# Performance work log

Hardware: AMD Instinct MI355X
Metric: run time of the kernel (lower is better)

Reference implementation:

```python
"""One inference step (DEPTH layers) of a hybrid decoder with parallel head groups.

Per layer (pre-RMSNorm, plain residual adds):
  x = x + 1/2 * SwiGLU_1(RMSNorm(x))                         (macaron half-step FFN)
  h = RMSNorm(x); P = h @ w_in, columns split into
      [q (2H*Dh) | k (2H*Dh) | v (H*2Dh) | u (512) | g (512)]
  head group A: differential attention, H=4 heads, each with two softmax maps
      (q1,k1),(q2,k2) of dim Dh=64 and a value of width 2*Dh, causal, with a T5
      relative-position bias (32 log buckets, one table shared by all layers),
      out = (softmax1 - lambda*softmax2) V, per-head RMSNorm, scaled (1-lambda_init)
  head group B: chunked gMLP spatial gating, 4 channel groups of 128:
      u = gelu(u), v = RMSNorm_group(gelu(g)), s = u * (tril(W_s) v + b) within
      128-position chunks
  x = x + concat(A, B) @ w_out
  x = x + 1/2 * SwiGLU_2(RMSNorm(x))
Final RMSNorm.

Inputs:
  x_prompt (BATCH, SEQ, D_MODEL), positions 0..SEQ-1
  x_sample (DEC_BATCH, DEC_SEQ, D_MODEL), positions PAST_LEN..PAST_LEN+DEC_SEQ-1
  cache_k  (DEPTH, N_POOL, PAGE_SIZE, 2*N_HEADS_A, HEAD_DIM)   paged keys (both maps)
  cache_v  (DEPTH, N_POOL, PAGE_SIZE, N_HEADS_A, 2*HEAD_DIM)   paged values
  page_table (DEC_BATCH, PAST_LEN // PAGE_SIZE) int32
  weights (see setup_inputs)
Returns the tuple
  (y_prompt      (BATCH, SEQ, D_MODEL),
   y_sample      (DEC_BATCH, DEC_SEQ, D_MODEL),
   k_prompt      (DEPTH, BATCH, SEQ, 2*N_HEADS_A, HEAD_DIM),
   v_prompt      (DEPTH, BATCH, SEQ, N_HEADS_A, 2*HEAD_DIM),
   k_sample      (DEPTH, DEC_BATCH, DEC_SEQ, 2*N_HEADS_A, HEAD_DIM),
   v_sample      (DEPTH, DEC_BATCH, DEC_SEQ, N_HEADS_A, 2*HEAD_DIM),
   gmlp_v_sample (DEPTH, DEC_BATCH, DEC_SEQ, GMLP_WIDTH))
"""
import math
import jax, jax.numpy as jnp
from jax import lax

D_MODEL = 1024
BATCH = 2
SEQ = 8192
DEPTH = 1
DEC_BATCH = 32
DEC_SEQ = 8
PAST_LEN = 8192
PAGE_SIZE = 128

ATTN_WIDTH = D_MODEL // 2
HEAD_DIM = 64
N_HEADS_A = ATTN_WIDTH // (2 * HEAD_DIM)
N_MAPS = 2 * N_HEADS_A
GMLP_WIDTH = D_MODEL - ATTN_WIDTH
N_GROUPS_B = 4
GROUP_B = GMLP_WIDTH // N_GROUPS_B
CHUNK = 128
IN_WIDTH = 3 * ATTN_WIDTH + 2 * GMLP_WIDTH
D_FF = 2816
N_BUCKETS = 32
MAX_DISTANCE = 128
Q_BLOCK = 128
EPS = 1e-6
NEG = -1e30


def rmsnorm(x, g):
    xf = x.astype(jnp.float32)
    y = xf * lax.rsqrt(jnp.mean(xf * xf, axis=-1, keepdims=True) + EPS)
    return (y * g.astype(jnp.float32)).astype(x.dtype)


def swiglu(h, w_gu, w_down):
    gate, up = jnp.split(h @ w_gu, 2, axis=-1)
    return (jax.nn.silu(gate) * up) @ w_down


def rel_bucket(d):
    n = jnp.maximum(d, 0)
    max_exact = N_BUCKETS // 2
    nf = jnp.maximum(n, 1).astype(jnp.float32)
    large = max_exact + (jnp.log(nf / max_exact) / math.log(MAX_DISTANCE / max_exact)
                         * (N_BUCKETS - max_exact)).astype(jnp.int32)
    large = jnp.minimum(large, N_BUCKETS - 1)
    return jnp.where(n < max_exact, n, large)


def diff_attend(q, k, v, q_pos, k_pos, rel_table, lam):
    d = q_pos[:, None] - k_pos[None, :]
    bias = jnp.moveaxis(rel_table.astype(jnp.float32)[rel_bucket(d)], -1, 0)
    logits = jnp.einsum('bqmd,bkmd->bmqk', q.astype(jnp.float32), k.astype(jnp.float32))
    logits = logits * (HEAD_DIM ** -0.5) + bias
    logits = jnp.where(d >= 0, logits, NEG)
    p = jax.nn.softmax(logits, axis=-1)
    b, _, tq, tk = p.shape
    p = p.reshape(b, N_HEADS_A, 2, tq, tk)
    a = p[:, :, 0] - lam * p[:, :, 1]
    return jnp.einsum('bhqk,bkhe->bqhe', a.astype(v.dtype), v)


def chunk_spatial(v, w_s, b_s):
    b, t, _ = v.shape
    n_chunks = -(-t // CHUNK)
    pad = n_chunks * CHUNK - t
    vp = jnp.pad(v, ((0, 0), (0, pad), (0, 0))).reshape(b, n_chunks, CHUNK, N_GROUPS_B, GROUP_B)
    w = w_s * jnp.tril(jnp.ones((CHUNK, CHUNK), w_s.dtype))
    s = jnp.einsum('gij,bcjgd->bcigd', w, vp) + b_s.T[None, None, :, :, None]
    return s.reshape(b, n_chunks * CHUNK, GMLP_WIDTH)[:, :t]


def layer_forward(x, attend, lam, lam_init, nf1, wf1gu, wf1d, nm, w_in, subln, gnorm,
                  w_s, b_s, w_out, nf2, wf2gu, wf2d):
    b, t, _ = x.shape
    x = x + 0.5 * swiglu(rmsnorm(x, nf1), wf1gu, wf1d)
    h = rmsnorm(x, nm)
    q, k, v, u_pre, g_pre = jnp.split(
        h @ w_in, [ATTN_WIDTH, 2 * ATTN_WIDTH, 3 * ATTN_WIDTH, 3 * ATTN_WIDTH + GMLP_WIDTH], axis=-1)
    q = q.reshape(b, t, N_MAPS, HEAD_DIM)
    k = k.reshape(b, t, N_MAPS, HEAD_DIM)
    v = v.reshape(b, t, N_HEADS_A, 2 * HEAD_DIM)
    o = attend(q, k, v, lam)
    o = (rmsnorm(o, subln) * (1.0 - lam_init)).reshape(b, t, ATTN_WIDTH)
    u = jax.nn.gelu(u_pre)
    gv = rmsnorm(jax.nn.gelu(g_pre).reshape(b, t, N_GROUPS_B, GROUP_B),
                 gnorm.reshape(N_GROUPS_B, GROUP_B)).reshape(b, t, GMLP_WIDTH)
    s = u * chunk_spatial(gv, w_s, b_s)
    x = x + jnp.concatenate([o, s], axis=-1) @ w_out
    x = x + 0.5 * swiglu(rmsnorm(x, nf2), wf2gu, wf2d)
    return x, k, v, gv


def setup_inputs(seed: int = 0) -> dict:
    key = jax.random.key(seed)
    ks = jax.random.split(key, 26)
    f32 = jnp.float32
    n_pages = PAST_LEN // PAGE_SIZE
    n_used = DEC_BATCH * n_pages
    n_pool = (n_used * 5) // 4
    nrm = lambda k, shape, s: jax.random.normal(k, shape, f32) * s
    gain = lambda k, shape: 1.0 + 0.02 * jax.random.normal(k, shape, f32)
    page_table = jax.random.permutation(ks[0], n_pool)[:n_used].reshape(DEC_BATCH, n_pages).astype(jnp.int32)
    return {
        "x_prompt": nrm(ks[1], (BATCH, SEQ, D_MODEL), 1.0),
        "x_sample": nrm(ks[2], (DEC_BATCH, DEC_SEQ, D_MODEL), 1.0),
        "cache_k": nrm(ks[3], (DEPTH, n_pool, PAGE_SIZE, N_MAPS, HEAD_DIM), 1.0),
        "cache_v": nrm(ks[4], (DEPTH, n_pool, PAGE_SIZE, N_HEADS_A, 2 * HEAD_DIM), 1.0),
        "page_table": page_table,
        "rel_table": nrm(ks[5], (N_BUCKETS, N_MAPS), 0.5),
        "norm_ffn1": gain(ks[6], (DEPTH, D_MODEL)),
        "w_ffn1_gu": nrm(ks[7], (DEPTH, D_MODEL, 2 * D_FF), D_MODEL ** -0.5),
        "w_ffn1_down": nrm(ks[8], (DEPTH, D_FF, D_MODEL), D_FF ** -0.5),
        "norm_mix": gain(ks[9], (DEPTH, D_MODEL)),
        "w_in": nrm(ks[10], (DEPTH, D_MODEL, IN_WIDTH), D_MODEL ** -0.5),
        "lambda_q1": nrm(ks[11], (DEPTH, HEAD_DIM), 0.1),
        "lambda_k1": nrm(ks[12], (DEPTH, HEAD_DIM), 0.1),
        "lambda_q2": nrm(ks[13], (DEPTH, HEAD_DIM), 0.1),
        "lambda_k2": nrm(ks[14], (DEPTH, HEAD_DIM), 0.1),
        "subln": gain(ks[15], (DEPTH, 2 * HEAD_DIM)),
        "gmlp_norm": gain(ks[16], (DEPTH, GMLP_WIDTH)),
        "w_spatial": nrm(ks[17], (DEPTH, N_GROUPS_B, CHUNK, CHUNK), CHUNK ** -0.5),
        "b_spatial": gain(ks[18], (DEPTH, N_GROUPS_B, CHUNK)),
        "w_out": nrm(ks[19], (DEPTH, D_MODEL, D_MODEL), D_MODEL ** -0.5),
        "norm_ffn2": gain(ks[20], (DEPTH, D_MODEL)),
        "w_ffn2_gu": nrm(ks[21], (DEPTH, D_MODEL, 2 * D_FF), D_MODEL ** -0.5),
        "w_ffn2_down": nrm(ks[22], (DEPTH, D_FF, D_MODEL), D_FF ** -0.5),
        "norm_final": gain(ks[23], (D_MODEL,)),
    }


def reference(x_prompt, x_sample, cache_k, cache_v, page_table, rel_table, norm_ffn1, w_ffn1_gu,
              w_ffn1_down, norm_mix, w_in, lambda_q1, lambda_k1, lambda_q2, lambda_k2, subln,
              gmlp_norm, w_spatial, b_spatial, w_out, norm_ffn2, w_ffn2_gu, w_ffn2_down, norm_final):
    bs = x_sample.shape[0]
    t_p = x_prompt.shape[1]
    t_s = x_sample.shape[1]
    n_pages = page_table.shape[1]
    past_len = n_pages * cache_k.shape[2]
    pos_p = jnp.arange(t_p, dtype=jnp.int32)
    pos_s = past_len + jnp.arange(t_s, dtype=jnp.int32)
    kpos_s = jnp.arange(past_len + t_s, dtype=jnp.int32)

    def attend_prompt(q, k, v, lam):
        b = q.shape[0]
        nb = t_p // Q_BLOCK
        qb = jnp.moveaxis(q.reshape(b, nb, Q_BLOCK, N_MAPS, HEAD_DIM), 1, 0)
        pb = pos_p.reshape(nb, Q_BLOCK)
        ob = lax.map(lambda a: diff_attend(a[0], k, v, a[1], pos_p, rel_table, lam), (qb, pb))
        return jnp.moveaxis(ob, 0, 1).reshape(b, t_p, N_HEADS_A, 2 * HEAD_DIM)

    xp, xs = x_prompt, x_sample
    kp_l, vp_l, ks_l, vs_l, gs_l = [], [], [], [], []
    for l in range(DEPTH):
        lam_init = 0.8 - 0.6 * math.exp(-0.3 * l)
        lam = (jnp.exp(jnp.sum(lambda_q1[l].astype(jnp.float32) * lambda_k1[l].astype(jnp.float32)))
               - jnp.exp(jnp.sum(lambda_q2[l].astype(jnp.float32) * lambda_k2[l].astype(jnp.float32)))
               + lam_init)
        ck, cv = cache_k[l], cache_v[l]

        def attend_sample(q, k, v, lam, ck=ck, cv=cv):
            k_past = ck[page_table].reshape(bs, past_len, N_MAPS, HEAD_DIM).astype(k.dtype)
            v_past = cv[page_table].reshape(bs, past_len, N_HEADS_A, 2 * HEAD_DIM).astype(v.dtype)
            k_all = jnp.concatenate([k_past, k], axis=1)
            v_all = jnp.concatenate([v_past, v], axis=1)
            return diff_attend(q, k_all, v_all, pos_s, kpos_s, rel_table, lam)

        w = (norm_ffn1[l], w_ffn1_gu[l], w_ffn1_down[l], norm_mix[l], w_in[l], subln[l],
             gmlp_norm[l], w_spatial[l], b_spatial[l], w_out[l], norm_ffn2[l], w_ffn2_gu[l],
             w_ffn2_down[l])
        xp, kp, vp, _ = layer_forward(xp, attend_prompt, lam, lam_init, *w)
        xs, kn, vn, gn = layer_forward(xs, attend_sample, lam, lam_init, *w)
        kp_l.append(kp)
        vp_l.append(vp)
        ks_l.append(kn)
        vs_l.append(vn)
        gs_l.append(gn)

    y_prompt = rmsnorm(xp, norm_final)
    y_sample = rmsnorm(xs, norm_final)
    k_prompt = jnp.stack(kp_l)
    v_prompt = jnp.stack(vp_l)
    k_sample = jnp.stack(ks_l)
    v_sample = jnp.stack(vs_l)
    gmlp_v_sample = jnp.stack(gs_l)
    return (y_prompt, y_sample, k_prompt, v_prompt, k_sample, v_sample, gmlp_v_sample)
```

## Files before the change

### kernel.hip

```cpp
#include <hip/hip_runtime.h>
#include <cstdio>
#include <cstdint>

#define LAS __attribute__((address_space(3)))
#define GAS __attribute__((address_space(1)))
typedef unsigned short bf16_t;
typedef short bf16x8 __attribute__((ext_vector_type(8)));
typedef short s16x4 __attribute__((ext_vector_type(4)));
typedef float f32x2 __attribute__((ext_vector_type(2)));
typedef float f32x4 __attribute__((ext_vector_type(4)));
typedef float f32x16 __attribute__((ext_vector_type(16)));
typedef unsigned u32x2 __attribute__((ext_vector_type(2)));
typedef unsigned u32x4 __attribute__((ext_vector_type(4)));

constexpr int DM = 1024, SEQ = 8192, MP = 16384, MS = 256, MT = 16640, DFF = 2816, NGU = 5632, NIN = 2560, AW = 512;
constexpr int NPAGES = 64, PAGE = 128;
constexpr float EPS = 1e-6f, LOG2E = 1.4426950408889634f, C2 = 0.125f * 1.4426950408889634f;
constexpr float LAM_INIT = 0.2f;
constexpr int NWAVES = 8;
#ifndef MK_N_LAUNCHES
#define MK_N_LAUNCHES 1
#endif
constexpr int N_LAUNCHES = MK_N_LAUNCHES;
constexpr int PER_PHASE = 9;
// ... 242 lines not shown
#undef PG8_SA
#undef PG8_SB
#undef PG8_STAGE
#undef PG8_LDA
#undef PG8_LDB
#undef PG8_MMA
#undef PG8_WAIT_V
#undef PG8_WAIT_L
#undef PG8_BAR
#undef PG8_SCHED
}
}

#define XB_TMO      128
#define XB_XCNT(j)  (256  + 64 * (j))
#define XB_XSUB(j)  (1280 + 64 * (j))
#define XB_XGEN(j)  (2304 + 64 * (j))
#define XB_TOP      3328
#define XB_TOPGEN   3392
#define XCD_BAR_WORDS 3456
#define XB_SPIN_CAP (1u << 18)
__device__ __forceinline__ unsigned xb_ld(unsigned* p)              { return __hip_atomic_load(p, __ATOMIC_RELAXED, __HIP_MEMORY_SCOPE_AGENT); }
__device__ __forceinline__ unsigned xb_add(unsigned* p, unsigned v) { return __hip_atomic_fetch_add(p, v, __ATOMIC_RELAXED, __HIP_MEMORY_SCOPE_AGENT); }
__device__ __forceinline__ unsigned xb_xcc_id() { return (unsigned)__builtin_amdgcn_s_getreg((3 << 11) | 20) & 0xFu; }
#define XB_SPIN(cond, bar) do { unsigned _sp = 0; while (cond) { __builtin_amdgcn_s_sleep(1); \
    if ((++_sp & 255u) == 0u) { if (xb_ld(&(bar)[XB_TMO])) break; if (_sp > XB_SPIN_CAP) { atomicAdd(&(bar)[XB_TMO], 1u); break; } } } } while (0)
struct XcdBarrier { unsigned* bar; unsigned x; volatile LAS unsigned* st; };
__device__ __forceinline__ XcdBarrier xcd_barrier_post(unsigned* bar, volatile LAS unsigned* st) {
    XcdBarrier b; b.bar = bar; b.x = xb_xcc_id(); b.st = st;
    if (threadIdx.x == 0) (void)xb_add(&bar[XB_XCNT(b.x)], 1u);
    return b;
}
__device__ __forceinline__ void xcd_barrier_complete(unsigned* bar, unsigned x, unsigned& nloc, unsigned& nx) {
    const unsigned G = gridDim.x * gridDim.y * gridDim.z;
    unsigned sum, cnt, mine, sp = 0u;
    for (;;) {
        sum = 0u; cnt = 0u; mine = 0u;
#pragma unroll
        for (unsigned j = 0; j < 16; ++j) { const unsigned c = xb_ld(&bar[XB_XCNT(j)]); sum += c; cnt += (c > 0u) ? 1u : 0u; mine = (j == x) ? c : mine; }
        if (sum == G) break;
        __builtin_amdgcn_s_sleep(1);
        if ((++sp & 255u) == 0u) { if (xb_ld(&bar[XB_TMO])) break; if (sp > XB_SPIN_CAP) { atomicAdd(&bar[XB_TMO], 1u); break; } }
    }
    nloc = mine > 0u ? mine : 1u; nx = cnt > 0u ? cnt : 1u;
}
__device__ __forceinline__ void xcd_barrier(const XcdBarrier& b) {
    asm volatile("s_waitcnt vmcnt(0)" ::: "memory");
    __syncthreads();
    if (threadIdx.x == 0) {
        unsigned* bar = b.bar;
        __builtin_amdgcn_s_waitcnt(0);
        unsigned nloc = b.st[0], nx = b.st[1];
        if (nloc == 0u) { xcd_barrier_complete(bar, b.x, nloc, nx); b.st[0] = nloc; b.st[1] = nx; }
        const unsigned old = xb_add(&bar[XB_XSUB(b.x)], 1u);
        const unsigned gen = old / nloc;
        if (old + 1u == (gen + 1u) * nloc) {
            __builtin_amdgcn_fence(__ATOMIC_RELEASE, "agent");
            asm volatile("s_waitcnt vmcnt(0)" ::: "memory");
            const unsigned og = xb_add(&bar[XB_TOP], 1u);
            const unsigned tg = og / nx;
            if (og + 1u == (tg + 1u) * nx) xb_add(&bar[XB_TOPGEN], 1u);
            else XB_SPIN(xb_ld(&bar[XB_TOPGEN]) == tg, bar);
            __builtin_amdgcn_fence(__ATOMIC_ACQUIRE, "agent");
            xb_add(&bar[XB_XGEN(b.x)], 1u);
            asm volatile("s_waitcnt vmcnt(0)" ::: "memory");
        } else {
            XB_SPIN(xb_ld(&bar[XB_XGEN(b.x)]) == gen, bar);
            __builtin_amdgcn_fence(__ATOMIC_ACQUIRE, "agent");
            asm volatile("s_waitcnt vmcnt(0)" ::: "memory");
        }
    }
    __syncthreads();
}

struct Args { const float* in[24]; const int* page_table; float* out; unsigned char* ws; int ph_lo, ph_hi, li, pad; };
enum { I_XP = 0, I_XS, I_CK, I_CV, I_PT, I_REL, I_NF1, I_WGU1, I_WD1, I_NM, I_WIN, I_LQ1, I_LK1, I_LQ2, I_LK2, I_SUBLN, I_GNORM, I_WS, I_BS, I_WOUT, I_NF2, I_WGU2, I_WD2, I_NFIN };

struct Frame {
    LAS unsigned char* lds; volatile LAS unsigned* MISC; unsigned* ctl;
    int tid, lane, wave, vcu, G;
    unsigned char* ws; float* out;
};

__device__ __forceinline__ void p0_transpose_item(const float* W, int K, int N, bf16_t* WT, int drow0, int k0, int n0, const float* gain, LAS float* scr, int lane) {
    const int rr = lane >> 3, c4 = 4 * (lane & 7);
    f32x4 v[8]; float g[8];
#pragma unroll
    for (int i = 0; i < 8; ++i) { const int kk = 8 * i + rr; v[i] = *(const f32x4*)(W + (size_t)(k0 + kk) * N + n0 + c4); g[i] = gain ? gain[k0 + kk] : 1.f; }
#pragma unroll
    for (int i = 0; i < 8; ++i) { const int kk = 8 * i + rr;
#pragma unroll
        for (int j = 0; j < 4; ++j) scr[kk * 33 + c4 + j] = v[i][j] * g[i]; }
    LDS_WAIT(); asm volatile("" ::: "memory");
    const int c = lane & 7;
#pragma unroll
    for (int j = 0; j < 4; ++j) { const int n = (lane >> 3) + 8 * j; const LAS float* s = scr + (8 * c) * 33 + n;
        u32x4 o; o.x = cvt_pk_bf16(s[0 * 33], s[1 * 33]); o.y = cvt_pk_bf16(s[2 * 33], s[3 * 33]); o.z = cvt_pk_bf16(s[4 * 33], s[5 * 33]); o.w = cvt_pk_bf16(s[6 * 33], s[7 * 33]);
        *(u32x4*)(WT + (size_t)(drow0 + n) * K + k0 + 8 * c) = o; }
    LDS_WAIT(); asm volatile("" ::: "memory");
}
__device__ __forceinline__ int gu_drow(int n0) { return (n0 < DFF) ? ((n0 >> 7) * 256 + (n0 & 127)) : (((n0 - DFF) >> 7) * 256 + 128 + ((n0 - DFF) & 127)); }

__device__ __forceinline__ void p0_prologue(Frame& F, const Args& a) {
    LAS float* scr = (LAS float*)(F.lds + F.wave * 16384);
    const int gw = F.vcu * NWAVES + F.wave, NGW = F.G * NWAVES;
    constexpr int I_GU = (DM / 64) * (NGU / 32), I_DN = (DFF / 64) * (DM / 32), I_IN = (DM / 64) * (NIN / 32), I_OUT = (DM / 64) * (DM / 32);
    constexpr int NITEMS = 2 * I_GU + 2 * I_DN + I_IN + I_OUT;
    for (int it = gw; it < NITEMS; it += NGW) {
        int r = it;
        if (r < I_GU) { const int nb = NGU / 32, k0 = 64 * (r / nb), n0 = 32 * (r % nb); p0_transpose_item(a.in[I_WGU1], DM, NGU, (bf16_t*)(F.ws + WS_WGU1), gu_drow(n0), k0, n0, a.in[I_NF1], scr, F.lane); continue; } r -= I_GU;
        if (r < I_GU) { const int nb = NGU / 32, k0 = 64 * (r / nb), n0 = 32 * (r % nb); p0_transpose_item(a.in[I_WGU2], DM, NGU, (bf16_t*)(F.ws + WS_WGU2), gu_drow(n0), k0, n0, a.in[I_NF2], scr, F.lane); continue; } r -= I_GU;
        if (r < I_DN) { const int nb = DM / 32, k0 = 64 * (r / nb), n0 = 32 * (r % nb); p0_transpose_item(a.in[I_WD1], DFF, DM, (bf16_t*)(F.ws + WS_WD1), n0, k0, n0, nullptr, scr, F.lane); continue; } r -= I_DN;
        if (r < I_DN) { const int nb = DM / 32, k0 = 64 * (r / nb), n0 = 32 * (r % nb); p0_transpose_item(a.in[I_WD2], DFF, DM, (bf16_t*)(F.ws + WS_WD2), n0, k0, n0, nullptr, scr, F.lane); continue; } r -= I_DN;
        if (r < I_IN) { const int nb = NIN / 32, k0 = 64 * (r / nb), n0 = 32 * (r % nb); p0_transpose_item(a.in[I_WIN], DM, NIN, (bf16_t*)(F.ws + WS_WIN), n0, k0, n0, a.in[I_NM], scr, F.lane); continue; } r -= I_IN;
        { const int nb = DM / 32, k0 = 64 * (r / nb), n0 = 32 * (r % nb); p0_transpose_item(a.in[I_WOUT], DM, DM, (bf16_t*)(F.ws + WS_WOUT), n0, k0, n0, nullptr, scr, F.lane); }
    }
    bf16_t* XB = (bf16_t*)(F.ws + WS_XB); float* SSQ = (float*)(F.ws + WS_SSQ);
    for (int m0 = gw; m0 < MT; m0 += 2 * NGW) {
        const int m1 = (m0 + NGW < MT) ? m0 + NGW : m0;
        const float* xr0 = (m0 < MP) ? a.in[I_XP] + (size_t)m0 * DM : a.in[I_XS] + (size_t)(m0 - MP) * DM;
        const float* xr1 = (m1 < MP) ? a.in[I_XP] + (size_t)m1 * DM : a.in[I_XS] + (size_t)(m1 - MP) * DM;
        f32x4 v0[4], v1[4]; float s0 = 0.f, s1 = 0.f;
#pragma unroll
        for (int j = 0; j < 4; ++j) { v0[j] = ((const f32x4*)xr0)[F.lane + 64 * j]; v1[j] = ((const f32x4*)xr1)[F.lane + 64 * j]; }
#pragma unroll
        for (int j = 0; j < 4; ++j) { s0 += (v0[j].x * v0[j].x + v0[j].y * v0[j].y) + (v0[j].z * v0[j].z + v0[j].w * v0[j].w); s1 += (v1[j].x * v1[j].x + v1[j].y * v1[j].y) + (v1[j].z * v1[j].z + v1[j].w * v1[j].w); }
#pragma unroll
        for (int o = 1; o < 64; o <<= 1) { s0 += __shfl_xor(s0, o); s1 += __shfl_xor(s1, o); }
        u32x2* o0 = (u32x2*)(XB + (size_t)m0 * DM) + F.lane; u32x2* o1 = (u32x2*)(XB + (size_t)m1 * DM) + F.lane;
#pragma unroll
        for (int j = 0; j < 4; ++j) { u32x2 w; w.x = cvt_pk_bf16(v0[j].x, v0[j].y); w.y = cvt_pk_bf16(v0[j].z, v0[j].w); o0[64 * j] = w;
                                      u32x2 w1; w1.x = cvt_pk_bf16(v1[j].x, v1[j].y); w1.y = cvt_pk_bf16(v1[j].z, v1[j].w); o1[64 * j] = w1; }
        if (F.lane < 16) { SSQ[(size_t)m0 * 16 + F.lane] = (F.lane == 0) ? s0 : 0.f; SSQ[(size_t)m1 * 16 + F.lane] = (F.lane == 0) ? s1 : 0.f; }
    }
    const int gt = F.vcu * 512 + F.tid, NGT = F.G * 512;
    bf16_t* WT = (bf16_t*)(F.ws + WS_WTRIL);
    for (int e = gt; e < 4 * 128 * 128; e += NGT) { const int i = (e >> 7) & 127, j = e & 127; const float w = (j <= i) ? a.in[I_WS][e] : 0.f; WT[e] = (bf16_t)(cvt_pk_bf16(w, 0.f) & 0xffffu); }
    float* BT = (float*)(F.ws + WS_BTAB);
    for (int e = gt; e < 8 * 128; e += NGT) { const int m = e >> 7, d = e & 127; int bk;
        if (d < 16) bk = d; else { bk = 16 + (int)(__logf((float)d * (1.f / 16.f)) / 2.0794415416798357f * 16.f); if (bk > 31) bk = 31; }
        BT[e] = a.in[I_REL][bk * 8 + m] * LOG2E; }
}

template <class Sched> __device__ __forceinline__ void rstab_fill(Frame& F, const Sched& S) {
    LAS float* rstab = (LAS float*)(F.lds + RSTAB_OFF); const float* SSQ = (const float*)(F.ws + WS_SSQ);
    pg8::Unit u;
    for (int i = 0; i < 6 && S.next(i, u); ++i) {
        if ((i & 1) == (F.tid >> 8)) { const int r = F.tid & 255; const f32x4* p = (const f32x4*)(SSQ + (size_t)(u.pm * 256 + r) * 16);
            const f32x4 a = p[0], b = p[1], c = p[2], d = p[3]; const f32x4 s = (a + b) + (c + d);
            rstab[i * 256 + r] = __builtin_amdgcn_rsqf(((s[0] + s[1]) + (s[2] + s[3])) * (1.f / DM) + EPS); }
    }
    __syncthreads();
}

template <int MODE> __device__ __forceinline__ void mini_gemm_resid(Frame& F, const bf16_t* A, const bf16_t* Bt, int K, const float* xold, int xoff, float* xnew, bf16_t* xb, float alpha) {
    LAS float* red = (LAS float*)F.lds;
    LAS float* ssr = (LAS float*)(F.lds + 32768);
    float* SSQ = (float*)(F.ws + WS_SSQ);
    const int fr = F.lane & 15, fq = F.lane >> 4, kw = K / 8;
    for (int t = F.vcu; t < 256; t += F.G) {
        const int rb = t >> 4, cb = t & 15;
        f32x4 acc[4];
#pragma unroll
        for (int n = 0; n < 4; ++n) acc[n] = (f32x4){0.f, 0.f, 0.f, 0.f};
        const bf16_t* ap = A + (size_t)(MP + 16 * rb + fr) * K + F.wave * kw + 8 * fq;
        const bf16_t* bp = Bt + (size_t)(64 * cb + fr) * K + F.wave * kw + 8 * fq;
        for (int s = 0; s < kw; s += 32) {
            const bf16x8 af = *(const bf16x8*)(ap + s);
#pragma unroll
            for (int n = 0; n < 4; ++n) { const bf16x8 bf = *(const bf16x8*)(bp + (size_t)16 * n * K + s); acc[n] = __builtin_amdgcn_mfma_f32_16x16x32_bf16(bf, af, acc[n], 0, 0, 0); }
        }
#pragma unroll
        for (int n = 0; n < 4; ++n) *(LAS f32x4*)(red + (F.wave * 64 + F.lane) * 16 + n * 4) = acc[n];
        __syncthreads();
        const int e = 2 * F.wave;
        f32x2 sum = (f32x2){0.f, 0.f};
#pragma unroll
        for (int w = 0; w < 8; ++w) { const f32x2 p = *(const LAS f32x2*)(red + (w * 64 + F.lane) * 16 + e); sum += p; }
        const int row = MP + 16 * rb + fr, col = 64 * cb + 16 * (e >> 2) + 4 * fq + (e & 3);
        const size_t off = (size_t)row * DM + col;
        f32x2 xo;
        if (MODE == 0) xo = *(const f32x2*)(xold + off - (size_t)xoff * DM);
        else { const unsigned w = *(const unsigned*)(xb + off); xo = (f32x2){__uint_as_float(w << 16), __uint_as_float(w & 0xffff0000u)}; }
        const f32x2 xn = xo + sum * alpha;
        if (MODE == 2) *(f32x2*)(xnew + off) = xn; else *(unsigned*)(xb + off) = cvt_pk_bf16(xn[0], xn[1]);
        float ss = xn[0] * xn[0] + xn[1] * xn[1]; ss += __shfl_xor(ss, 16); ss += __shfl_xor(ss, 32);
        if (fq == 0) ssr[F.wave * 16 + fr] = ss;
        __syncthreads();
        if (F.tid < 16) { float s = 0.f;
#pragma unroll
            for (int w = 0; w < 8; ++w) s += ssr[w * 16 + F.tid];
            SSQ[(size_t)(MP + 16 * rb + F.tid) * 16 + cb] = s; }
        __syncthreads();
    }
}

namespace att {
typedef LAS const char* lds_cptr;
typedef short v4i16_t __attribute__((ext_vector_type(4)));
__device__ __forceinline__ int crow(int r, int hi) { return (r & 3) + 8 * (r >> 2) + 4 * hi; }
__device__ __forceinline__ void glds16(const void* gsrc, unsigned lds_dst) { unsigned keep;
    asm volatile("s_mov_b32 %0, m0\n\ts_mov_b32 m0, %2\n\ts_nop 0\n\tglobal_load_lds_dwordx4 %1, off\n\ts_mov_b32 m0, %0" : "=&s"(keep) : "v"(gsrc), "s"(lds_dst) : "memory"); }
__device__ __forceinline__ s16x4 vtr(lds_cptr p) { return __builtin_bit_cast(s16x4, __builtin_amdgcn_ds_read_tr16_b64_v4i16((LAS v4i16_t*)p)); }
#define MX3(a, b, c) __builtin_fmaxf(__builtin_fmaxf((a), (b)), (c))
__device__ __forceinline__ float rowmax32(const f32x16& p0, const f32x16& p1) {
    float a = MX3(p0[0], p0[1], p1[0]), b = MX3(p0[2], p0[3], p1[1]); a = MX3(a, p1[2], p1[3]);
#pragma unroll
    for (int r = 4; r < 16; r += 4) { a = MX3(a, p0[r], p0[r + 1]); b = MX3(b, p0[r + 2], p0[r + 3]); a = MX3(a, p1[r], p1[r + 1]); b = MX3(b, p1[r + 2], p1[r + 3]); }
    const float m = __builtin_fmaxf(a, b);
    return __builtin_fmaxf(m, __shfl_xor(m, 32));
}
#define WAIT_BAR(N) asm volatile("s_waitcnt vmcnt(" #N ") lgkmcnt(0)\n\ts_barrier" ::: "memory")
constexpr int BUFB = 32768, NBUF = 3;
constexpr int L_WSF = 98304, L_LINV = 98304 + 2048, L_BTAB = 98304 + 4096, L_MISC = 98304 + 8192;
constexpr float THR = 6.0f;

__device__ __forceinline__ void attn_unit(int b, int h, int qb, const bf16_t* Qb, const bf16_t* Kb, const bf16_t* Vb, bf16_t* MIX, const float* subln, float lam, LAS unsigned char* lds) {
    const int tid = threadIdx.x, lane = tid & 63, r32 = lane & 31, hi = lane >> 5; const int wid = __builtin_amdgcn_readfirstlane(tid >> 6);
    const int mi = wid >> 2, sub = wid & 3;
    const int q0 = qb * 128, qw = q0 + 32 * sub, NT = (q0 + 128) / 64;
    const size_t rowbase = (size_t)b * SEQ;
    const unsigned lds0 = (unsigned)(uintptr_t)lds;
    const bf16_t* ksrc0 = Kb + (rowbase + lane) * AW + (2 * h) * 64 + wid * 8;
    const bf16_t* ksrc1 = ksrc0 + 64;
    const bf16_t* vsrc0 = Vb + (rowbase + 16 * (wid & 3) + (lane >> 2)) * AW + h * 128 + (wid >> 2) * 32 + (lane & 3) * 8;
    const bf16_t* vsrc1 = vsrc0 + 64;
#define DMA_TILE(t, boff) do { const size_t go_ = (size_t)(t) * 64 * AW; const unsigned bo_ = lds0 + (boff) + wid * 1024; \
        glds16(ksrc0 + go_, (unsigned)__builtin_amdgcn_readfirstlane(bo_)); glds16(ksrc1 + go_, (unsigned)__builtin_amdgcn_readfirstlane(bo_ + 8192)); \
        glds16(vsrc0 + go_, (unsigned)__builtin_amdgcn_readfirstlane(bo_ + 16384)); glds16(vsrc1 + go_, (unsigned)__builtin_amdgcn_readfirstlane(bo_ + 16384 + 8192)); } while (0)
    DMA_TILE(0, 0); DMA_TILE(1, BUFB);
    bf16x8 qr[4];
    { const bf16_t* Qw = Qb + (rowbase + qw + r32) * AW + (2 * h + mi) * 64 + hi * 8;
#pragma unroll
      for (int d0 = 0; d0 < 4; ++d0) qr[d0] = *(const bf16x8*)(Qw + d0 * 16); }
    LAS float* wsf = (LAS float*)(lds + L_WSF) + wid * 64;
    const LAS float* bt = (const LAS float*)(lds + L_BTAB) + (2 * h + mi) * 128;
    const float b31 = bt[127];
    float mhat = -INFINITY, l_reg = 0.f;
    f32x16 o[4];
#pragma unroll
    for (int d = 0; d < 4; ++d) o[d] = f32x16{};
    const lds_cptr kp0 = (lds_cptr)lds + mi * 8192 + hi * 1024 + r32 * 16;
    const lds_cptr vp0 = (lds_cptr)lds + 16384 + ((lane >> 4) & 1) * 32 + (lane & 3) * 8 + (4 * hi + ((lane & 15) >> 2)) * 64;
    int sl = 0, sl2 = 2 * BUFB;
#pragma unroll 1
    for (int t = 0; t < NT; ++t) {
        if (t + 1 < NT) WAIT_BAR(4); else WAIT_BAR(0);
        if (t + 2 < NT) DMA_TILE(t + 2, sl2);
        const int k0 = 64 * t;
        if (k0 <= qw + 31) {
            f32x16 p0 = f32x16{}, p1 = f32x16{};
#pragma unroll
            for (int d0 = 0; d0 < 4; ++d0) {
                const bf16x8 k0f = *(const LAS bf16x8*)(kp0 + sl + d0 * 2048), k1f = *(const LAS bf16x8*)(kp0 + sl + d0 * 2048 + 512);
                p0 = __builtin_amdgcn_mfma_f32_32x32x16_bf16(k0f, qr[d0], p0, 0, 0, 0); p1 = __builtin_amdgcn_mfma_f32_32x32x16_bf16(k1f, qr[d0], p1, 0, 0, 0);
            }
            float cadd = b31;
            if (k0 + 63 > qw - 113) {
                cadd = 0.f; const int dq = qw + r32 - k0 - 4 * hi;
#pragma unroll
                for (int r = 0; r < 16; ++r) { const int d0_ = dq - ((r & 3) + 8 * (r >> 2)), d1_ = d0_ - 32;
                    p0[r] = (d0_ < 0) ? -INFINITY : p0[r] + bt[d0_ > 127 ? 127 : d0_];
                    p1[r] = (d1_ < 0) ? -INFINITY : p1[r] + bt[d1_ > 127 ? 127 : d1_]; }
            }
            const float rm = rowmax32(p0, p1) + cadd;
            if (__any(rm > mhat + THR)) {
                const float mnew = __builtin_fmaxf(mhat, rm); const float f = __builtin_amdgcn_exp2f(mhat - mnew); mhat = mnew; l_reg *= f;
                if (hi == 0) wsf[r32] = f;
                LDS_WAIT();
#pragma unroll
                for (int r = 0; r < 16; ++r) { const float fr_ = wsf[crow(r, hi)];
#pragma unroll
                    for (int d = 0; d < 4; ++d) o[d][r] *= fr_; }
            }
            const float nm = cadd - mhat; float sacc = 0.f;
#pragma unroll
            for (int r = 0; r < 16; ++r) { p0[r] = __builtin_amdgcn_exp2f(p0[r] + nm); p1[r] = __builtin_amdgcn_exp2f(p1[r] + nm); sacc += p0[r] + p1[r]; }
            l_reg += sacc;
            u32x4 pw[4];
#pragma unroll
            for (int j = 0; j < 4; ++j) { pw[0][j] = cvt_pk_bf16(p0[2 * j], p0[2 * j + 1]); pw[1][j] = cvt_pk_bf16(p0[8 + 2 * j], p0[8 + 2 * j + 1]);
                                          pw[2][j] = cvt_pk_bf16(p1[2 * j], p1[2 * j + 1]); pw[3][j] = cvt_pk_bf16(p1[8 + 2 * j], p1[8 + 2 * j + 1]); }
#pragma unroll
            for (int ks = 0; ks < 4; ++ks)
#pragma unroll
                for (int d = 0; d < 4; ++d) {
                    const s16x4 lo = vtr(vp0 + sl + d * 4096 + ks * 1024), hh = vtr(vp0 + sl + d * 4096 + ks * 1024 + 512);
                    const bf16x8 vf = (bf16x8){lo[0], lo[1], lo[2], lo[3], hh[0], hh[1], hh[2], hh[3]};
                    o[d] = __builtin_amdgcn_mfma_f32_32x32x16_bf16(__builtin_bit_cast(bf16x8, pw[ks]), vf, o[d], 0, 0, 0);
                }
        }
        sl = (sl == 2 * BUFB) ? 0 : sl + BUFB; sl2 = (sl2 == 2 * BUFB) ? 0 : sl2 + BUFB;
    }
    l_reg += __shfl_xor(l_reg, 32);
    WAIT_BAR(0);
    int hiF = hi, r32F = r32; asm volatile("" : "+v"(hiF), "+v"(r32F));
    LAS float* linv = (LAS float*)(lds + L_LINV);
    if (hiF == 0) linv[(mi * 4 + sub) * 32 + r32F] = l_reg;
    LAS float* stg = (LAS float*)lds + sub * 4096 + hiF * 512 + r32F;
    if (mi == 1) {
#pragma unroll
        for (int r = 0; r < 16; ++r)
#pragma unroll
            for (int d = 0; d < 4; ++d) stg[crow(r, 0) * 128 + d * 32] = o[d][r];
    }
    WAIT_BAR(0);
    if (mi == 0) {
        float sg[4];
#pragma unroll
        for (int d = 0; d < 4; ++d) sg[d] = subln[d * 32 + r32F] * (1.f - LAM_INIT);
        bf16_t* dst = MIX + (rowbase + qw + 4 * hiF) * DM + h * 128 + r32F;
        const LAS float* lv = linv + sub * 32 + 4 * hiF;
#pragma unroll
        for (int r = 0; r < 16; ++r) { const int row = crow(r, 0);
            const float a = __builtin_amdgcn_rcpf(lv[row]), bq = lam * __builtin_amdgcn_rcpf(lv[128 + row]);
            float v[4]; float ss = 0.f;
#pragma unroll
            for (int d = 0; d < 4; ++d) { v[d] = o[d][r] * a - bq * stg[row * 128 + d * 32]; ss += v[d] * v[d]; }
            ss += __shfl_xor(ss, 1); ss += __shfl_xor(ss, 2); ss += __shfl_xor(ss, 4); ss += __shfl_xor(ss, 8); ss += __shfl_xor(ss, 16);
            const float sc = __builtin_amdgcn_rsqf(ss * (1.f / 128.f) + EPS);
#pragma unroll
            for (int d = 0; d < 4; ++d) dst[(size_t)row * DM + d * 32] = (bf16_t)(cvt_pk_bf16(v[d] * sc * sg[d], 0.f) & 0xffffu);
        }
    }
    WAIT_BAR(0);
#undef DMA_TILE
}

__device__ __forceinline__ void spatial_unit(int c, int g, const bf16_t* GVb, const bf16_t* Ub, const bf16_t* WT, const float* bs, bf16_t* MIX, LAS unsigned char* lds) {
    const int tid = threadIdx.x, lane = tid & 63, r32 = lane & 31, hi = lane >> 5; const int wid = __builtin_amdgcn_readfirstlane(tid >> 6);
    const int ib = wid & 3, chh = wid >> 2;
    const unsigned lds0 = (unsigned)(uintptr_t)lds;
    const size_t row0 = (size_t)c * 128;
    VM_WAIT();
#pragma unroll
    for (int j = 0; j < 4; ++j) { const int p = wid + 8 * j, jt = p >> 4, db = (p >> 2) & 3, kg = p & 3;
        const bf16_t* src = GVb + (row0 + 64 * jt + 16 * kg + (lane >> 2)) * AW + g * 128 + db * 32 + (lane & 3) * 8;
        glds16(src, (unsigned)__builtin_amdgcn_readfirstlane(lds0 + jt * 16384 + (db * 4 + kg) * 1024)); }
    f32x16 o[2]; o[0] = f32x16{}; o[1] = f32x16{};
    const bf16_t* wrow = WT + ((size_t)g * 128 + 32 * ib + r32) * 128 + 4 * hi;
    WAIT_BAR(0);
    const lds_cptr vp0 = (lds_cptr)lds + ((lane >> 4) & 1) * 32 + (lane & 3) * 8 + (4 * hi + ((lane & 15) >> 2)) * 64;
#pragma unroll 1
    for (int ks = 0; ks < 2 * ib + 2; ++ks) {
        const u32x2 a0 = *(const u32x2*)(wrow + 16 * ks), a1 = *(const u32x2*)(wrow + 16 * ks + 8);
        const u32x4 aw = (u32x4){a0.x, a0.y, a1.x, a1.y};
        const int jt = ks >> 2, kk = ks & 3;
#pragma unroll
        for (int d = 0; d < 2; ++d) { const int db = 2 * chh + d;
            const s16x4 lo = vtr(vp0 + jt * 16384 + db * 4096 + kk * 1024), hh = vtr(vp0 + jt * 16384 + db * 4096 + kk * 1024 + 512);
            const bf16x8 vf = (bf16x8){lo[0], lo[1], lo[2], lo[3], hh[0], hh[1], hh[2], hh[3]};
            o[d] = __builtin_amdgcn_mfma_f32_32x32x16_bf16(__builtin_bit_cast(bf16x8, aw), vf, o[d], 0, 0, 0); }
    }
    int hiF = hi, r32F = r32; asm volatile("" : "+v"(hiF), "+v"(r32F));
#pragma unroll
    for (int r = 0; r < 16; ++r) { const int i = 32 * ib + crow(r, 0) + 4 * hiF; const float bi = bs[g * 128 + i];
#pragma unroll
        for (int d = 0; d < 2; ++d) { const int ch = g * 128 + (2 * chh + d) * 32 + r32F;
            const float uu = bf2f(Ub[(row0 + i) * AW + ch]);
            MIX[(row0 + i) * DM + 512 + ch] = (bf16_t)(cvt_pk_bf16(uu * (o[d][r] + bi), 0.f) & 0xffffu); } }
    WAIT_BAR(0);
}

__device__ __forceinline__ void sample_unit(int b, int h, const float* ck, const float* cv, const int* pt, const bf16_t* Qb, const bf16_t* Kb, const bf16_t* Vb, const bf16_t* Ub,
                                            const float* gs, const float* wsp, const float* bsp, bf16_t* MIX, const float* subln, float lam, LAS unsigned char* lds) {
    int tid = threadIdx.x; const int wid = __builtin_amdgcn_readfirstlane(tid >> 6);
    asm volatile("" : "+v"(tid));
    const int lane = tid & 63, fr = lane & 15, fq = lane >> 4;
    LAS float* P = (LAS float*)(lds + wid * 4096);
    LAS float* Fv = P + 512;
    const LAS float* btl = (const LAS float*)(lds + L_BTAB);
    LAS float* part = (LAS float*)(lds + 32768);
    bf16x8 qf[2][2];
#pragma unroll
    for (int mi = 0; mi < 2; ++mi)
#pragma unroll
// ... 250 lines not shown
```

Baseline: 1.320 ms.

## Software-pipeline attention QK with softmax/PV and prefetch prologue loads

The attention inner loop moves from a 3-slot to a 4-slot LDS ring, keeping three K/V tiles in flight. The QK^T MFMAs for the next tile are issued inside the current tile's softmax and PV step, so matrix-core work overlaps with the exp and max math. The prologue's weight-transpose and x-to-bf16 conversion loops are also software-pipelined, loading the next item before storing the current one. In exchange, register pressure rises, the per-tile causal skip check is dropped, and the loop is unrolled by two, which assumes an even tile count.

```diff
diff --git a/kernel.hip b/kernel.hip
--- a/kernel.hip
+++ b/kernel.hip
@@ -348,11 +348,15 @@
     unsigned char* ws; float* out;
 };
 
-__device__ __forceinline__ void p0_transpose_item(const float* W, int K, int N, bf16_t* WT, int drow0, int k0, int n0, const float* gain, LAS float* scr, int lane) {
+struct TItem { const float* W; const float* gain; bf16_t* WT; int K, N, drow0, k0, n0; };
+__device__ __forceinline__ int gu_drow(int n0) { return (n0 < DFF) ? ((n0 >> 7) * 256 + (n0 & 127)) : (((n0 - DFF) >> 7) * 256 + 128 + ((n0 - DFF) & 127)); }
+__device__ __forceinline__ void p0_item_load(const TItem& t, int lane, f32x4 (&v)[8], float (&g)[8]) {
     const int rr = lane >> 3, c4 = 4 * (lane & 7);
-    f32x4 v[8]; float g[8];
-#pragma unroll
-    for (int i = 0; i < 8; ++i) { const int kk = 8 * i + rr; v[i] = *(const f32x4*)(W + (size_t)(k0 + kk) * N + n0 + c4); g[i] = gain ? gain[k0 + kk] : 1.f; }
+#pragma unroll
+    for (int i = 0; i < 8; ++i) { const int kk = 8 * i + rr; v[i] = *(const f32x4*)(t.W + (size_t)(t.k0 + kk) * t.N + t.n0 + c4); g[i] = t.gain ? t.gain[t.k0 + kk] : 1.f; }
+}
+__device__ __forceinline__ void p0_item_store(const TItem& t, int lane, const f32x4 (&v)[8], const float (&g)[8], LAS float* scr) {
+    const int rr = lane >> 3, c4 = 4 * (lane & 7);
 #pragma unroll
     for (int i = 0; i < 8; ++i) { const int kk = 8 * i + rr;
 #pragma unroll
@@ -362,43 +366,62 @@
 #pragma unroll
     for (int j = 0; j < 4; ++j) { const int n = (lane >> 3) + 8 * j; const LAS float* s = scr + (8 * c) * 33 + n;
         u32x4 o; o.x = cvt_pk_bf16(s[0 * 33], s[1 * 33]); o.y = cvt_pk_bf16(s[2 * 33], s[3 * 33]); o.z = cvt_pk_bf16(s[4 * 33], s[5 * 33]); o.w = cvt_pk_bf16(s[6 * 33], s[7 * 33]);
-        *(u32x4*)(WT + (size_t)(drow0 + n) * K + k0 + 8 * c) = o; }
+        *(u32x4*)(t.WT + (size_t)(t.drow0 + n) * t.K + t.k0 + 8 * c) = o; }
     LDS_WAIT(); asm volatile("" ::: "memory");
 }
-__device__ __forceinline__ int gu_drow(int n0) { return (n0 < DFF) ? ((n0 >> 7) * 256 + (n0 & 127)) : (((n0 - DFF) >> 7) * 256 + 128 + ((n0 - DFF) & 127)); }
 
 __device__ __forceinline__ void p0_prologue(Frame& F, const Args& a) {
     LAS float* scr = (LAS float*)(F.lds + F.wave * 16384);
     const int gw = F.vcu * NWAVES + F.wave, NGW = F.G * NWAVES;
     constexpr int I_GU = (DM / 64) * (NGU / 32), I_DN = (DFF / 64) * (DM / 32), I_IN = (DM / 64) * (NIN / 32), I_OUT = (DM / 64) * (DM / 32);
     constexpr int NITEMS = 2 * I_GU + 2 * I_DN + I_IN + I_OUT;
-    for (int it = gw; it < NITEMS; it += NGW) {
-        int r = it;
-        if (r < I_GU) { const int nb = NGU / 32, k0 = 64 * (r / nb), n0 = 32 * (r % nb); p0_transpose_item(a.in[I_WGU1], DM, NGU, (bf16_t*)(F.ws + WS_WGU1), gu_drow(n0), k0, n0, a.in[I_NF1], scr, F.lane); continue; } r -= I_GU;
-        if (r < I_GU) { const int nb = NGU / 32, k0 = 64 * (r / nb), n0 = 32 * (r % nb); p0_transpose_item(a.in[I_WGU2], DM, NGU, (bf16_t*)(F.ws + WS_WGU2), gu_drow(n0), k0, n0, a.in[I_NF2], scr, F.lane); continue; } r -= I_GU;
-        if (r < I_DN) { const int nb = DM / 32, k0 = 64 * (r / nb), n0 = 32 * (r % nb); p0_transpose_item(a.in[I_WD1], DFF, DM, (bf16_t*)(F.ws + WS_WD1), n0, k0, n0, nullptr, scr, F.lane); continue; } r -= I_DN;
-        if (r < I_DN) { const int nb = DM / 32, k0 = 64 * (r / nb), n0 = 32 * (r % nb); p0_transpose_item(a.in[I_WD2], DFF, DM, (bf16_t*)(F.ws + WS_WD2), n0, k0, n0, nullptr, scr, F.lane); continue; } r -= I_DN;
-        if (r < I_IN) { const int nb = NIN / 32, k0 = 64 * (r / nb), n0 = 32 * (r % nb); p0_transpose_item(a.in[I_WIN], DM, NIN, (bf16_t*)(F.ws + WS_WIN), n0, k0, n0, a.in[I_NM], scr, F.lane); continue; } r -= I_IN;
-        { const int nb = DM / 32, k0 = 64 * (r / nb), n0 = 32 * (r % nb); p0_transpose_item(a.in[I_WOUT], DM, DM, (bf16_t*)(F.ws + WS_WOUT), n0, k0, n0, nullptr, scr, F.lane); }
+    auto decode = [&](int it) -> TItem { int r = it; TItem t;
+        if (r < I_GU) { const int nb = NGU / 32; t.k0 = 64 * (r / nb); t.n0 = 32 * (r % nb); t.W = a.in[I_WGU1]; t.gain = a.in[I_NF1]; t.WT = (bf16_t*)(F.ws + WS_WGU1); t.K = DM; t.N = NGU; t.drow0 = gu_drow(t.n0); return t; } r -= I_GU;
+        if (r < I_GU) { const int nb = NGU / 32; t.k0 = 64 * (r / nb); t.n0 = 32 * (r % nb); t.W = a.in[I_WGU2]; t.gain = a.in[I_NF2]; t.WT = (bf16_t*)(F.ws + WS_WGU2); t.K = DM; t.N = NGU; t.drow0 = gu_drow(t.n0); return t; } r -= I_GU;
+        if (r < I_DN) { const int nb = DM / 32; t.k0 = 64 * (r / nb); t.n0 = 32 * (r % nb); t.W = a.in[I_WD1]; t.gain = nullptr; t.WT = (bf16_t*)(F.ws + WS_WD1); t.K = DFF; t.N = DM; t.drow0 = t.n0; return t; } r -= I_DN;
+        if (r < I_DN) { const int nb = DM / 32; t.k0 = 64 * (r / nb); t.n0 = 32 * (r % nb); t.W = a.in[I_WD2]; t.gain = nullptr; t.WT = (bf16_t*)(F.ws + WS_WD2); t.K = DFF; t.N = DM; t.drow0 = t.n0; return t; } r -= I_DN;
+        if (r < I_IN) { const int nb = NIN / 32; t.k0 = 64 * (r / nb); t.n0 = 32 * (r % nb); t.W = a.in[I_WIN]; t.gain = a.in[I_NM]; t.WT = (bf16_t*)(F.ws + WS_WIN); t.K = DM; t.N = NIN; t.drow0 = t.n0; return t; } r -= I_IN;
+        { const int nb = DM / 32; t.k0 = 64 * (r / nb); t.n0 = 32 * (r % nb); t.W = a.in[I_WOUT]; t.gain = nullptr; t.WT = (bf16_t*)(F.ws + WS_WOUT); t.K = DM; t.N = DM; t.drow0 = t.n0; return t; } };
+    if (gw < NITEMS) {
+        const int nmine = (NITEMS - gw + NGW - 1) / NGW, last = gw + (nmine - 1) * NGW;
+        TItem cur = decode(gw); f32x4 vc[8]; float gc[8]; p0_item_load(cur, F.lane, vc, gc);
+#pragma unroll 1
+        for (int i = 0; i < nmine; ++i) {
+            const int nit = (gw + (i + 1) * NGW <= last) ? gw + (i + 1) * NGW : last;
+            const TItem nxt = decode(nit); f32x4 vn[8]; float gn[8]; p0_item_load(nxt, F.lane, vn, gn);
+            p0_item_store(cur, F.lane, vc, gc, scr);
+            cur = nxt;
+#pragma unroll
+            for (int j = 0; j < 8; ++j) { vc[j] = vn[j]; gc[j] = gn[j]; }
+        }
     }
     bf16_t* XB = (bf16_t*)(F.ws + WS_XB); float* SSQ = (float*)(F.ws + WS_SSQ);
-    for (int m0 = gw; m0 < MT; m0 += 2 * NGW) {
-        const int m1 = (m0 + NGW < MT) ? m0 + NGW : m0;
-        const float* xr0 = (m0 < MP) ? a.in[I_XP] + (size_t)m0 * DM : a.in[I_XS] + (size_t)(m0 - MP) * DM;
-        const float* xr1 = (m1 < MP) ? a.in[I_XP] + (size_t)m1 * DM : a.in[I_XS] + (size_t)(m1 - MP) * DM;
-        f32x4 v0[4], v1[4]; float s0 = 0.f, s1 = 0.f;
-#pragma unroll
-        for (int j = 0; j < 4; ++j) { v0[j] = ((const f32x4*)xr0)[F.lane + 64 * j]; v1[j] = ((const f32x4*)xr1)[F.lane + 64 * j]; }
-#pragma unroll
-        for (int j = 0; j < 4; ++j) { s0 += (v0[j].x * v0[j].x + v0[j].y * v0[j].y) + (v0[j].z * v0[j].z + v0[j].w * v0[j].w); s1 += (v1[j].x * v1[j].x + v1[j].y * v1[j].y) + (v1[j].z * v1[j].z + v1[j].w * v1[j].w); }
-#pragma unroll
-        for (int o = 1; o < 64; o <<= 1) { s0 += __shfl_xor(s0, o); s1 += __shfl_xor(s1, o); }
-        u32x2* o0 = (u32x2*)(XB + (size_t)m0 * DM) + F.lane; u32x2* o1 = (u32x2*)(XB + (size_t)m1 * DM) + F.lane;
-#pragma unroll
-        for (int j = 0; j < 4; ++j) { u32x2 w; w.x = cvt_pk_bf16(v0[j].x, v0[j].y); w.y = cvt_pk_bf16(v0[j].z, v0[j].w); o0[64 * j] = w;
-                                      u32x2 w1; w1.x = cvt_pk_bf16(v1[j].x, v1[j].y); w1.y = cvt_pk_bf16(v1[j].z, v1[j].w); o1[64 * j] = w1; }
-        if (F.lane < 16) { SSQ[(size_t)m0 * 16 + F.lane] = (F.lane == 0) ? s0 : 0.f; SSQ[(size_t)m1 * 16 + F.lane] = (F.lane == 0) ? s1 : 0.f; }
-    }
+    { const int npair = (MT - gw + 2 * NGW - 1) / (2 * NGW);
+      auto rowp = [&](int m) -> const f32x4* { return (const f32x4*)((m < MP) ? a.in[I_XP] + (size_t)m * DM : a.in[I_XS] + (size_t)(m - MP) * DM) + F.lane; };
+      f32x4 c0[4], c1[4]; int m0 = gw, m1 = (gw + NGW < MT) ? gw + NGW : gw;
+      { const f32x4* p0 = rowp(m0); const f32x4* p1 = rowp(m1);
+#pragma unroll
+        for (int j = 0; j < 4; ++j) { c0[j] = p0[64 * j]; c1[j] = p1[64 * j]; } }
+#pragma unroll 1
+      for (int i = 0; i < npair; ++i) {
+          int n0 = m0 + 2 * NGW, n1 = m0 + 3 * NGW; if (n0 >= MT) n0 = m0; if (n1 >= MT) n1 = n0;
+          f32x4 d0[4], d1[4]; { const f32x4* p0 = rowp(n0); const f32x4* p1 = rowp(n1);
+#pragma unroll
+            for (int j = 0; j < 4; ++j) { d0[j] = p0[64 * j]; d1[j] = p1[64 * j]; } }
+          float s0 = 0.f, s1 = 0.f;
+#pragma unroll
+          for (int j = 0; j < 4; ++j) { s0 += (c0[j].x * c0[j].x + c0[j].y * c0[j].y) + (c0[j].z * c0[j].z + c0[j].w * c0[j].w); s1 += (c1[j].x * c1[j].x + c1[j].y * c1[j].y) + (c1[j].z * c1[j].z + c1[j].w * c1[j].w); }
+#pragma unroll
+          for (int o = 1; o < 64; o <<= 1) { s0 += __shfl_xor(s0, o); s1 += __shfl_xor(s1, o); }
+          u32x2* o0 = (u32x2*)(XB + (size_t)m0 * DM) + F.lane; u32x2* o1 = (u32x2*)(XB + (size_t)m1 * DM) + F.lane;
+#pragma unroll
+          for (int j = 0; j < 4; ++j) { u32x2 w; w.x = cvt_pk_bf16(c0[j].x, c0[j].y); w.y = cvt_pk_bf16(c0[j].z, c0[j].w); o0[64 * j] = w;
+                                        u32x2 w1; w1.x = cvt_pk_bf16(c1[j].x, c1[j].y); w1.y = cvt_pk_bf16(c1[j].z, c1[j].w); o1[64 * j] = w1; }
+          if (F.lane < 16) { SSQ[(size_t)m0 * 16 + F.lane] = (F.lane == 0) ? s0 : 0.f; SSQ[(size_t)m1 * 16 + F.lane] = (F.lane == 0) ? s1 : 0.f; }
+          m0 = n0; m1 = n1;
+#pragma unroll
+          for (int j = 0; j < 4; ++j) { c0[j] = d0[j]; c1[j] = d1[j]; }
+      } }
     const int gt = F.vcu * 512 + F.tid, NGT = F.G * 512;
     bf16_t* WT = (bf16_t*)(F.ws + WS_WTRIL);
     for (int e = gt; e < 4 * 128 * 128; e += NGT) { const int i = (e >> 7) & 127, j = e & 127; const float w = (j <= i) ? a.in[I_WS][e] : 0.f; WT[e] = (bf16_t)(cvt_pk_bf16(w, 0.f) & 0xffffu); }
@@ -477,8 +500,9 @@
     return __builtin_fmaxf(m, __shfl_xor(m, 32));
 }
 #define WAIT_BAR(N) asm volatile("s_waitcnt vmcnt(" #N ") lgkmcnt(0)\n\ts_barrier" ::: "memory")
-constexpr int BUFB = 32768, NBUF = 3;
-constexpr int L_WSF = 98304, L_LINV = 98304 + 2048, L_BTAB = 98304 + 4096, L_MISC = 98304 + 8192;
+constexpr int BUFB = 32768, NBUF = 4;
+constexpr int L_WSF = RING_BYTES + 512, L_LINV = L_WSF + 2048, L_BTAB = L_LINV + 1024;
+static_assert(L_BTAB + 4096 <= LDS_BYTES, "attention LDS map");
 constexpr float THR = 6.0f;
 
 __device__ __forceinline__ void attn_unit(int b, int h, int qb, const bf16_t* Qb, const bf16_t* Kb, const bf16_t* Vb, bf16_t* MIX, const float* subln, float lam, LAS unsigned char* lds) {
@@ -494,7 +518,7 @@
 #define DMA_TILE(t, boff) do { const size_t go_ = (size_t)(t) * 64 * AW; const unsigned bo_ = lds0 + (boff) + wid * 1024; \
         glds16(ksrc0 + go_, (unsigned)__builtin_amdgcn_readfirstlane(bo_)); glds16(ksrc1 + go_, (unsigned)__builtin_amdgcn_readfirstlane(bo_ + 8192)); \
         glds16(vsrc0 + go_, (unsigned)__builtin_amdgcn_readfirstlane(bo_ + 16384)); glds16(vsrc1 + go_, (unsigned)__builtin_amdgcn_readfirstlane(bo_ + 16384 + 8192)); } while (0)
-    DMA_TILE(0, 0); DMA_TILE(1, BUFB);
+    DMA_TILE(0, 0); DMA_TILE(1, BUFB); if (NT > 2) DMA_TILE(2, 2 * BUFB);
     bf16x8 qr[4];
     { const bf16_t* Qw = Qb + (rowbase + qw + r32) * AW + (2 * h + mi) * 64 + hi * 8;
 #pragma unroll
@@ -508,56 +532,49 @@
     for (int d = 0; d < 4; ++d) o[d] = f32x16{};
     const lds_cptr kp0 = (lds_cptr)lds + mi * 8192 + hi * 1024 + r32 * 16;
     const lds_cptr vp0 = (lds_cptr)lds + 16384 + ((lane >> 4) & 1) * 32 + (lane & 3) * 8 + (4 * hi + ((lane & 15) >> 2)) * 64;
-    int sl = 0, sl2 = 2 * BUFB;
+#define QK_TILE(P0, P1, boff) do { P0 = f32x16{}; P1 = f32x16{}; \
+        _Pragma("unroll") for (int d0 = 0; d0 < 4; ++d0) { \
+            const bf16x8 k0f_ = *(const LAS bf16x8*)(kp0 + (boff) + d0 * 2048), k1f_ = *(const LAS bf16x8*)(kp0 + (boff) + d0 * 2048 + 512); \
+            P0 = __builtin_amdgcn_mfma_f32_32x32x16_bf16(k0f_, qr[d0], P0, 0, 0, 0); P1 = __builtin_amdgcn_mfma_f32_32x32x16_bf16(k1f_, qr[d0], P1, 0, 0, 0); } } while (0)
+#define SM_PV(P0, P1, N0, N1, t_, boff, nboff) do { const int k0_ = 64 * (t_); \
+        float cadd = b31; \
+        if (k0_ + 63 > qw - 113) { cadd = 0.f; const int dq = qw + r32 - k0_ - 4 * hi; \
+            _Pragma("unroll") for (int r = 0; r < 16; ++r) { const int d0_ = dq - ((r & 3) + 8 * (r >> 2)), d1_ = d0_ - 32; \
+                P0[r] = (d0_ < 0) ? -INFINITY : P0[r] + bt[d0_ > 127 ? 127 : d0_]; \
+                P1[r] = (d1_ < 0) ? -INFINITY : P1[r] + bt[d1_ > 127 ? 127 : d1_]; } } \
+        const float rm = rowmax32(P0, P1) + cadd; \
+        if (__any(rm > mhat + THR)) { \
+            const float mnew = __builtin_fmaxf(mhat, rm); const float f = __builtin_amdgcn_exp2f(mhat - mnew); mhat = mnew; l_reg *= f; \
+            if (hi == 0) wsf[r32] = f; \
+            LDS_WAIT(); \
+            _Pragma("unroll") for (int r = 0; r < 16; ++r) { const float fr_ = wsf[crow(r, hi)]; \
+                _Pragma("unroll") for (int d = 0; d < 4; ++d) o[d][r] *= fr_; } } \
+        const float nm = cadd - mhat; float sacc = 0.f; \
+        QK_TILE(N0, N1, nboff);     \
+        _Pragma("unroll") for (int r = 0; r < 16; ++r) { P0[r] = __builtin_amdgcn_exp2f(P0[r] + nm); P1[r] = __builtin_amdgcn_exp2f(P1[r] + nm); sacc += P0[r] + P1[r]; } \
+        l_reg += sacc; \
+        u32x4 pw[4]; \
+        _Pragma("unroll") for (int j = 0; j < 4; ++j) { pw[0][j] = cvt_pk_bf16(P0[2 * j], P0[2 * j + 1]); pw[1][j] = cvt_pk_bf16(P0[8 + 2 * j], P0[8 + 2 * j + 1]); \
+                                                      pw[2][j] = cvt_pk_bf16(P1[2 * j], P1[2 * j + 1]); pw[3][j] = cvt_pk_bf16(P1[8 + 2 * j], P1[8 + 2 * j + 1]); } \
+        _Pragma("unroll") for (int ks = 0; ks < 4; ++ks) _Pragma("unroll") for (int d = 0; d < 4; ++d) { \
+            const s16x4 lo = vtr(vp0 + (boff) + d * 4096 + ks * 1024), hh = vtr(vp0 + (boff) + d * 4096 + ks * 1024 + 512); \
+            const bf16x8 vf = (bf16x8){lo[0], lo[1], lo[2], lo[3], hh[0], hh[1], hh[2], hh[3]}; \
+            o[d] = __builtin_amdgcn_mfma_f32_32x32x16_bf16(__builtin_bit_cast(bf16x8, pw[ks]), vf, o[d], 0, 0, 0); } } while (0)
+#define STEP(PC0, PC1, PN0, PN1, t_) do { const int tt_ = (t_); \
+        if (tt_ + 2 < NT) WAIT_BAR(4); else WAIT_BAR(0); \
+        if (tt_ + 3 < NT) DMA_TILE(tt_ + 3, ((tt_ + 3) & 3) * BUFB); \
+        SM_PV(PC0, PC1, PN0, PN1, tt_, (tt_ & 3) * BUFB, ((tt_ + 1) & 3) * BUFB); } while (0)
+    f32x16 pA0, pA1, pB0, pB1;
+    if (NT > 2) WAIT_BAR(8); else WAIT_BAR(4);
+    QK_TILE(pA0, pA1, 0);
 #pragma unroll 1
-    for (int t = 0; t < NT; ++t) {
-        if (t + 1 < NT) WAIT_BAR(4); else WAIT_BAR(0);
-        if (t + 2 < NT) DMA_TILE(t + 2, sl2);
-        const int k0 = 64 * t;
-        if (k0 <= qw + 31) {
-            f32x16 p0 = f32x16{}, p1 = f32x16{};
-#pragma unroll
-            for (int d0 = 0; d0 < 4; ++d0) {
-                const bf16x8 k0f = *(const LAS bf16x8*)(kp0 + sl + d0 * 2048), k1f = *(const LAS bf16x8*)(kp0 + sl + d0 * 2048 + 512);
-                p0 = __builtin_amdgcn_mfma_f32_32x32x16_bf16(k0f, qr[d0], p0, 0, 0, 0); p1 = __builtin_amdgcn_mfma_f32_32x32x16_bf16(k1f, qr[d0], p1, 0, 0, 0);
-            }
-            float cadd = b31;
-            if (k0 + 63 > qw - 113) {
-                cadd = 0.f; const int dq = qw + r32 - k0 - 4 * hi;
-#pragma unroll
-                for (int r = 0; r < 16; ++r) { const int d0_ = dq - ((r & 3) + 8 * (r >> 2)), d1_ = d0_ - 32;
-                    p0[r] = (d0_ < 0) ? -INFINITY : p0[r] + bt[d0_ > 127 ? 127 : d0_];
-                    p1[r] = (d1_ < 0) ? -INFINITY : p1[r] + bt[d1_ > 127 ? 127 : d1_]; }
-            }
-            const float rm = rowmax32(p0, p1) + cadd;
-            if (__any(rm > mhat + THR)) {
-                const float mnew = __builtin_fmaxf(mhat, rm); const float f = __builtin_amdgcn_exp2f(mhat - mnew); mhat = mnew; l_reg *= f;
-                if (hi == 0) wsf[r32] = f;
-                LDS_WAIT();
-#pragma unroll
-                for (int r = 0; r < 16; ++r) { const float fr_ = wsf[crow(r, hi)];
-#pragma unroll
-                    for (int d = 0; d < 4; ++d) o[d][r] *= fr_; }
-            }
-            const float nm = cadd - mhat; float sacc = 0.f;
-#pragma unroll
-            for (int r = 0; r < 16; ++r) { p0[r] = __builtin_amdgcn_exp2f(p0[r] + nm); p1[r] = __builtin_amdgcn_exp2f(p1[r] + nm); sacc += p0[r] + p1[r]; }
-            l_reg += sacc;
-            u32x4 pw[4];
-#pragma unroll
-            for (int j = 0; j < 4; ++j) { pw[0][j] = cvt_pk_bf16(p0[2 * j], p0[2 * j + 1]); pw[1][j] = cvt_pk_bf16(p0[8 + 2 * j], p0[8 + 2 * j + 1]);
-                                          pw[2][j] = cvt_pk_bf16(p1[2 * j], p1[2 * j + 1]); pw[3][j] = cvt_pk_bf16(p1[8 + 2 * j], p1[8 + 2 * j + 1]); }
-#pragma unroll
-            for (int ks = 0; ks < 4; ++ks)
-#pragma unroll
-                for (int d = 0; d < 4; ++d) {
-                    const s16x4 lo = vtr(vp0 + sl + d * 4096 + ks * 1024), hh = vtr(vp0 + sl + d * 4096 + ks * 1024 + 512);
-                    const bf16x8 vf = (bf16x8){lo[0], lo[1], lo[2], lo[3], hh[0], hh[1], hh[2], hh[3]};
-                    o[d] = __builtin_amdgcn_mfma_f32_32x32x16_bf16(__builtin_bit_cast(bf16x8, pw[ks]), vf, o[d], 0, 0, 0);
-                }
-        }
-        sl = (sl == 2 * BUFB) ? 0 : sl + BUFB; sl2 = (sl2 == 2 * BUFB) ? 0 : sl2 + BUFB;
-    }
+    for (int t = 0; t < NT; t += 2) {
+        STEP(pA0, pA1, pB0, pB1, t);
+        STEP(pB0, pB1, pA0, pA1, t + 1);
+    }
+#undef STEP
+#undef SM_PV
+#undef QK_TILE
     l_reg += __shfl_xor(l_reg, 32);
     WAIT_BAR(0);
     int hiF = hi, r32F = r32; asm volatile("" : "+v"(hiF), "+v"(r32F));
```

New measurement: 1.262 ms. 1.05x faster.
